# Optimization experiments

Hardware: AMD Instinct MI355X
Metric: run time of the kernel (lower is better)

The kernel has to match this reference:

```python
"""Hybrid bidirectional encoder layer (post-norm DeepNorm), applied with shared weights to two request groups.

Inputs:  x_prompt (BATCH, SEQ, D_MODEL), x_sample (DEC_BATCH, DEC_SEQ, D_MODEL), per-layer weights with leading DEPTH axis.
Outputs: (y_prompt (BATCH, SEQ, D_MODEL), y_sample (DEC_BATCH, DEC_SEQ, D_MODEL)).

Per layer:
  proj = x @ w_in, columns partitioned into [diff-attn q | diff-attn k | diff-attn v | win q | win k | win v | gate_a | gate_b]
  branch A: differential attention (8 heads, two softmax maps per head, learned lambda, per-head RMSNorm, ALiBi)
  branch B: windowed GQA (16 q heads / 4 kv heads, |t-s| <= 128, learned per-head sink logit, ALiBi), banded blocks
  mix = (sigmoid(gate_a) * (A @ w_br_a) + sigmoid(gate_b) * (B @ w_br_b)) @ w_out
  x = LayerNorm(alpha * x + mix);  x = LayerNorm(alpha * x + relu(x @ w_ff1 + b_ff1)^2 @ w_ff2 + b_ff2)
"""
import math
import jax, jax.numpy as jnp
from jax import lax
import numpy as np

D_MODEL = 1024
BATCH = 8
SEQ = 8192
DEPTH = 1
DEC_BATCH = 2
DEC_SEQ = 16384

DA_HEADS = 8
DA_HEAD_DIM = 64
DA_Q = DA_HEADS * 2 * DA_HEAD_DIM
DA_K = DA_HEADS * 2 * DA_HEAD_DIM
DA_V = DA_HEADS * 2 * DA_HEAD_DIM
WG_HEADS = 16
WG_KV_HEADS = 4
WG_HEAD_DIM = 64
WG_Q = WG_HEADS * WG_HEAD_DIM
WG_KV = WG_KV_HEADS * WG_HEAD_DIM
WINDOW = 128
BLOCK = 128
N_BRANCH = 2
GATE_COLS = N_BRANCH * D_MODEL
IN_COLS = DA_Q + DA_K + DA_V + WG_Q + 2 * WG_KV + GATE_COLS
IN_SPLITS = (DA_Q, DA_Q + DA_K, DA_Q + DA_K + DA_V, DA_Q + DA_K + DA_V + WG_Q,
             DA_Q + DA_K + DA_V + WG_Q + WG_KV, DA_Q + DA_K + DA_V + WG_Q + 2 * WG_KV)
D_FF = 4 * D_MODEL
DEEPNORM_ALPHA = (2.0 * DEPTH) ** 0.25
DEEPNORM_BETA = (8.0 * DEPTH) ** -0.25
LN_EPS = 1e-5
NEG_BIG = -1e30


def alibi_slopes(n_heads):
    return jnp.asarray(2.0 ** (-8.0 * np.arange(1, n_heads + 1) / n_heads), dtype=jnp.float32)


def layer_norm(x, g, b):
    xf = x.astype(jnp.float32)
    mu = jnp.mean(xf, axis=-1, keepdims=True)
    xc = xf - mu
    var = jnp.mean(xc * xc, axis=-1, keepdims=True)
    return (xc * lax.rsqrt(var + LN_EPS) * g.astype(jnp.float32) + b.astype(jnp.float32)).astype(x.dtype)


def diff_attention(q, k, v, lam, lam_init, subln_g):
    """q, k: (B, S, H, 2, dh); v: (B, S, H, 2*dh). Dense bidirectional, swept in 128-query blocks."""
    B, S, H, _, dh = q.shape
    nb = S // BLOCK
    scale = dh ** -0.5
    slopes = alibi_slopes(H)
    kpos = jnp.arange(S, dtype=jnp.float32)
    qb = q.reshape(B, nb, BLOCK, H, 2, dh).transpose(1, 0, 2, 3, 4, 5)

    def one_block(args):
        i, qi = args
        qpos = (i * BLOCK + jnp.arange(BLOCK)).astype(jnp.float32)
        bias = -slopes[:, None, None] * jnp.abs(qpos[:, None] - kpos[None, :])
        s = jnp.einsum('bqhcd,bkhcd->bchqk', qi, k).astype(jnp.float32) * scale + bias
        p = jax.nn.softmax(s, axis=-1)
        a = p[:, 0] - lam * p[:, 1]
        return jnp.einsum('bhqk,bkhe->bqhe', a.astype(v.dtype), v)

    o = lax.map(one_block, (jnp.arange(nb), qb))
    o = o.transpose(1, 0, 2, 3, 4).reshape(B, S, H, 2 * dh)
    of = o.astype(jnp.float32)
    of = of * lax.rsqrt(jnp.mean(of * of, axis=-1, keepdims=True) + LN_EPS)
    of = of * subln_g.astype(jnp.float32) * (1.0 - lam_init)
    return of.astype(v.dtype).reshape(B, S, H * 2 * dh)


def window_attention(q, k, v, sink):
    """q: (B, S, H, dh); k, v: (B, S, G, dh). Each token attends to |t-s| <= WINDOW, plus a per-head sink logit."""
    B, S, H, dh = q.shape
    G = k.shape[2]
    R = H // G
    nb = S // BLOCK
    scale = dh ** -0.5
    qb = q.reshape(B, nb, BLOCK, G, R, dh)
    pad = ((0, 0), (BLOCK, BLOCK), (0, 0), (0, 0))

    def bands(t):
        tp = jnp.pad(t, pad).reshape(B, nb + 2, BLOCK, G, dh)
        return jnp.concatenate([tp[:, :-2], tp[:, 1:-1], tp[:, 2:]], axis=2)

    kb = bands(k)
    vb = bands(v)
    qi = jnp.arange(BLOCK)
    kj = jnp.arange(3 * BLOCK)
    rel = qi[:, None] - kj[None, :] + BLOCK
    dist = jnp.abs(rel).astype(jnp.float32)
    spos = jnp.arange(nb)[:, None] * BLOCK - BLOCK + kj[None, :]
    valid = (jnp.abs(rel) <= WINDOW)[None] & ((spos >= 0) & (spos < S))[:, None, :]
    slopes = alibi_slopes(H).reshape(G, R)
    s = jnp.einsum('bnqgrd,bnkgd->bngrqk', qb, kb).astype(jnp.float32) * scale
    s = s - slopes[:, :, None, None] * dist
    s = jnp.where(valid[None, :, None, None], s, NEG_BIG)
    sk = sink.astype(jnp.float32).reshape(G, R)[None, None, :, :, None, None]
    m = jnp.maximum(jnp.max(s, axis=-1, keepdims=True), sk)
    e = jnp.exp(s - m)
    p = e / (jnp.sum(e, axis=-1, keepdims=True) + jnp.exp(sk - m))
    o = jnp.einsum('bngrqk,bnkgd->bnqgrd', p.astype(v.dtype), vb)
    return o.reshape(B, S, H * dh)


def encoder_layer(x, l, w_in, b_gate, lam_q1, lam_k1, lam_q2, lam_k2, subln_g, sink_logit,
                  w_br_a, w_br_b, w_out, ln1_g, ln1_b, w_ff1, b_ff1, w_ff2, b_ff2, ln2_g, ln2_b):
    B, S, _ = x.shape
    proj = jnp.einsum('bsd,de->bse', x, w_in)
    da_q, da_k, da_v, wg_q, wg_k, wg_v, g_ab = jnp.split(proj, IN_SPLITS, axis=-1)

    lam_init = 0.8 - 0.6 * math.exp(-0.3 * l)
    lam = (jnp.exp(jnp.sum(lam_q1.astype(jnp.float32) * lam_k1.astype(jnp.float32)))
           - jnp.exp(jnp.sum(lam_q2.astype(jnp.float32) * lam_k2.astype(jnp.float32))) + lam_init)
    o_a = diff_attention(da_q.reshape(B, S, DA_HEADS, 2, DA_HEAD_DIM),
                         da_k.reshape(B, S, DA_HEADS, 2, DA_HEAD_DIM),
                         da_v.reshape(B, S, DA_HEADS, 2 * DA_HEAD_DIM),
                         lam, lam_init, subln_g)

    o_b = window_attention(wg_q.reshape(B, S, WG_HEADS, WG_HEAD_DIM),
                           wg_k.reshape(B, S, WG_KV_HEADS, WG_HEAD_DIM),
                           wg_v.reshape(B, S, WG_KV_HEADS, WG_HEAD_DIM),
                           sink_logit)

    gates = jax.nn.sigmoid(g_ab.astype(jnp.float32) + b_gate.astype(jnp.float32)).astype(x.dtype)
    g_a, g_b = jnp.split(gates, 2, axis=-1)
    merged = g_a * jnp.einsum('bse,ed->bsd', o_a, w_br_a) + g_b * jnp.einsum('bse,ed->bsd', o_b, w_br_b)
    mix = jnp.einsum('bsd,de->bse', merged, w_out)
    x = layer_norm(DEEPNORM_ALPHA * x + mix, ln1_g, ln1_b)

    h = jax.nn.relu(jnp.einsum('bsd,df->bsf', x, w_ff1) + b_ff1)
    f = jnp.einsum('bsf,fd->bsd', h * h, w_ff2) + b_ff2
    return layer_norm(DEEPNORM_ALPHA * x + f, ln2_g, ln2_b)


def setup_inputs(seed: int = 0) -> dict:
    key = jax.random.key(seed)
    ks = jax.random.split(key, 24)
    nrm = jax.random.normal
    f32 = jnp.float32
    col_scale = jnp.concatenate([
        jnp.ones((DA_Q + DA_K,), f32),
        jnp.full((DA_V,), DEEPNORM_BETA, f32),
        jnp.ones((WG_Q + WG_KV,), f32),
        jnp.full((WG_KV,), DEEPNORM_BETA, f32),
        jnp.ones((GATE_COLS,), f32)])
    w_in = nrm(ks[2], (DEPTH, D_MODEL, IN_COLS), f32) * (D_MODEL ** -0.5) * col_scale
    return {
        "x_prompt": nrm(ks[0], (BATCH, SEQ, D_MODEL), f32),
        "x_sample": nrm(ks[1], (DEC_BATCH, DEC_SEQ, D_MODEL), f32),
        "w_in": w_in,
        "b_gate": 0.02 * nrm(ks[3], (DEPTH, GATE_COLS), f32),
        "lam_q1": 0.1 * nrm(ks[4], (DEPTH, DA_HEAD_DIM), f32),
        "lam_k1": 0.1 * nrm(ks[5], (DEPTH, DA_HEAD_DIM), f32),
        "lam_q2": 0.1 * nrm(ks[6], (DEPTH, DA_HEAD_DIM), f32),
        "lam_k2": 0.1 * nrm(ks[7], (DEPTH, DA_HEAD_DIM), f32),
        "subln_g": 1.0 + 0.02 * nrm(ks[8], (DEPTH, 2 * DA_HEAD_DIM), f32),
        "sink_logit": 0.5 * nrm(ks[9], (DEPTH, WG_HEADS), f32),
        "w_br_a": nrm(ks[10], (DEPTH, DA_HEADS * 2 * DA_HEAD_DIM, D_MODEL), f32) * ((DA_HEADS * 2 * DA_HEAD_DIM) ** -0.5) * DEEPNORM_BETA,
        "w_br_b": nrm(ks[11], (DEPTH, WG_Q, D_MODEL), f32) * (WG_Q ** -0.5) * DEEPNORM_BETA,
        "w_out": nrm(ks[12], (DEPTH, D_MODEL, D_MODEL), f32) * (D_MODEL ** -0.5) * DEEPNORM_BETA,
        "ln1_g": 1.0 + 0.02 * nrm(ks[13], (DEPTH, D_MODEL), f32),
        "ln1_b": 0.02 * nrm(ks[14], (DEPTH, D_MODEL), f32),
        "w_ff1": nrm(ks[15], (DEPTH, D_MODEL, D_FF), f32) * (D_MODEL ** -0.5) * DEEPNORM_BETA,
        "b_ff1": 0.02 * nrm(ks[16], (DEPTH, D_FF), f32),
        "w_ff2": nrm(ks[17], (DEPTH, D_FF, D_MODEL), f32) * (D_FF ** -0.5) * DEEPNORM_BETA,
        "b_ff2": 0.02 * nrm(ks[18], (DEPTH, D_MODEL), f32),
        "ln2_g": 1.0 + 0.02 * nrm(ks[19], (DEPTH, D_MODEL), f32),
        "ln2_b": 0.02 * nrm(ks[20], (DEPTH, D_MODEL), f32),
    }


def reference(x_prompt, x_sample, w_in, b_gate, lam_q1, lam_k1, lam_q2, lam_k2, subln_g, sink_logit,
              w_br_a, w_br_b, w_out, ln1_g, ln1_b, w_ff1, b_ff1, w_ff2, b_ff2, ln2_g, ln2_b):
    def run(x):
        for l in range(DEPTH):
            x = encoder_layer(x, l, w_in[l], b_gate[l], lam_q1[l], lam_k1[l], lam_q2[l], lam_k2[l],
                              subln_g[l], sink_logit[l], w_br_a[l], w_br_b[l], w_out[l],
                              ln1_g[l], ln1_b[l], w_ff1[l], b_ff1[l], w_ff2[l], b_ff2[l], ln2_g[l], ln2_b[l])
        return x

    y_prompt = run(x_prompt)
    y_sample = run(x_sample)
    return (y_prompt, y_sample)
```

## Files before the change

### kernel.hip

```cpp
#include <hip/hip_runtime.h>
#include <hip/hip_cooperative_groups.h>
#include <cstdio>
#include <cstdint>
namespace cg = cooperative_groups;

namespace pg8 {
#define PG8_LAS __attribute__((address_space(3)))
typedef unsigned short bf16_t;
typedef short bf16x8 __attribute__((ext_vector_type(8)));
typedef float f32x4 __attribute__((ext_vector_type(4)));
typedef unsigned u32x4 __attribute__((ext_vector_type(4)));
constexpr int BM = 256, BK = 64, HALF = 128, HTB = HALF * BK * 2  , STAGE_BYTES = 8 * HTB, NXCD = 8, WGM = 8;

__host__ __device__ __forceinline__ int lds_byte(int r, int c) { const int st = (r >> 4) * 2 + (c >> 5), rr = r & 15, cc = c & 31, ob = rr * 64 + cc * 2; return st * 1024 + (ob ^ (((ob >> 9) & 1) << 5)); }
__host__ __device__ __forceinline__ void stage_rc(int b, int& R, int& C) { const int st = b / 1024, sb = b % 1024, swz = sb ^ (((sb >> 9) & 1) << 5); R = (st >> 1) * 16 + swz / 64; C = (st & 1) * 32 + (swz % 64) / 2; }
__host__ __device__ __forceinline__ int perm32(int rho) { const int n = rho >> 4, i = rho & 15; return 8 * (i >> 2) + 4 * n + (i & 3); }

struct Unit { int pm, pn; };
struct Gemm { const bf16_t* A; const bf16_t* Bt; int M, N, K, lda, ldb; };

struct StaticOrder {
    int nM, nN, nwg, G, c;
    __host__ __device__ void init(int M, int N, int G_, int c_) { nM = M / BM; nN = N / BM; nwg = nM * nN; G = G_; c = c_; }
    __host__ __device__ bool next(int i, Unit& u) const {
// ... 313 lines not shown
    float l = 0.f;
    f32x16 o[4];
#pragma unroll
    for (int eb = 0; eb < 4; ++eb)
#pragma unroll
        for (int i = 0; i < 16; ++i) o[eb][i] = 0.f;
    const int kread = r * DKP + c * 128 + hh * 16;
    const int vreadr = (4 * hh + ((lane & 15) >> 2)) * 64 + ((lane >> 4) & 1) * 32 + (lane & 3) * 8;
    if (fast) {
        const float slope2 = -nslope2; const int qw0 = q0 + qsub * 32;
        typedef float f32x2 __attribute__((ext_vector_type(2)));
        constexpr int RK = 0, RV = 65536, RS = 16384;
        const int krow = 4 * wid + (lane >> 4);
        const bf16_t* kgd = Kp + (size_t)(rowbase + krow) * 1024 + h * 128 + (((lane & 15) ^ (krow & 15)) * 8);
        const bf16_t* vgd = Vp + (size_t)(rowbase + 16 * (wid & 3) + (lane >> 2)) * 1024 + h * 128 + ((wid >> 2) * 4 + (lane & 3)) * 8;
#define DF_DMA(g, l) __builtin_amdgcn_global_load_lds((const unsigned*)(g), (ATT_LAS unsigned*)(l), 16, 0, 0)
#define DF_DMAK(tt, slot) do { const bf16_t* g_ = kgd + (size_t)(tt) * 64 * 1024; const ldsp l_ = lds + RK + (slot) * RS + wid * 1024; DF_DMA(g_, l_); DF_DMA(g_ + 32 * 1024, l_ + 8192); } while (0)
#define DF_DMAV(tt, slot) do { const bf16_t* g_ = vgd + (size_t)(tt) * 64 * 1024; const ldsp l_ = lds + RV + (slot) * RS + wid * 1024; DF_DMA(g_, l_); DF_DMA(g_ + 64, l_ + 8192); } while (0)
#define DF_CF(i) ((float)(((i) & 3) + 8 * ((i) >> 2)))
#define DF_INIT(S0, S1, tt) do { const int tb_ = (tt) * 64; const float db_ = (float)(tb_ + 4 * hh - qpos); \
        if (tb_ + 63 < qw0 || tb_ > qw0 + 31) { const float a_ = (tb_ + 63 < qw0) ? slope2 : -slope2, bl_ = (tt) > thi ? -INFINITY : a_ * db_;   \
            _Pragma("unroll") for (int i = 0; i < 16; ++i) { S0[i] = __builtin_fmaf(a_, DF_CF(i), bl_); S1[i] = __builtin_fmaf(a_, DF_CF(i) + 32.f, bl_); } } \
        else { _Pragma("unroll") for (int i = 0; i < 16; ++i) { S0[i] = nslope2 * __builtin_fabsf(db_ + DF_CF(i)); S1[i] = nslope2 * __builtin_fabsf(db_ + DF_CF(i) + 32.f); } } } while (0)
#define DF_VLOAD(ARR, vb, eb) do { _Pragma("unroll") for (int kk = 0; kk < 4; ++kk) { const s16x4 lo_ = vtr((vb) + (eb) * 4096 + kk * 1024), hi_ = vtr((vb) + (eb) * 4096 + kk * 1024 + 512); \
        ARR[kk] = __builtin_shufflevector(lo_, hi_, 0, 1, 2, 3, 4, 5, 6, 7); } } while (0)
#define DF_SB() __builtin_amdgcn_sched_barrier(0)
#define DF_CL(tt) ((tt) < thi ? (tt) : thi)
        f32x2 l2 = {0.f, 0.f};
        const int n = thi - tlo + 1;
        int koff[4];
#pragma unroll
        for (int ks = 0; ks < 4; ++ks) koff[ks] = r * 256 + (((c * 8 + 2 * ks + hh) ^ (r & 15)) << 4);
        DF_DMAK(tlo, 0); DF_DMAV(tlo, 3);
        DF_DMAK(DF_CL(tlo + 1), 1); DF_DMAV(tlo, 0);
        DF_DMAK(DF_CL(tlo + 2), 2); DF_DMAV(DF_CL(tlo + 1), 1);
        f32x16 sa0, sa1, sb0, sb1; bf16x8 pf[4];
#pragma unroll
        for (int i = 0; i < 16; ++i) { sa0[i] = 0.f; sa1[i] = 0.f; }
        const int n2 = n + (n & 1);
#define DF_SGB(mask, cnt) __builtin_amdgcn_sched_group_barrier((mask), (cnt), 0)
#define DF_PIN(x) asm volatile("" : "+v"(x))
#define DF_STEP(SO0, SO1, SN0, SN1, jj) do { \
            const int T_ = tlo + (jj); \
              \
            asm volatile("s_waitcnt vmcnt(8)" ::: "memory"); __builtin_amdgcn_s_barrier(); asm volatile("" ::: "memory"); \
            DF_DMAK(DF_CL(T_ + 3), ((jj) + 3) & 3); DF_DMAV(DF_CL(T_ + 2), ((jj) + 2) & 3); \
            DF_INIT(SN0, SN1, T_); \
            const ldsp kb_ = lds + RK + ((jj) & 3) * RS; \
            const ldsp vb_ = lds + RV + (((jj) + 3) & 3) * RS + vreadr; \
            bf16x8 kf[8], vA[4], vB[4]; \
            _Pragma("unroll") for (int ks = 0; ks < 4; ++ks) { kf[2 * ks] = *(const ATT_LAS bf16x8*)(kb_ + koff[ks]); kf[2 * ks + 1] = *(const ATT_LAS bf16x8*)(kb_ + koff[ks] + 8192); } \
            DF_VLOAD(vA, vb_, 0); \
            DF_SB(); \
              \
            _Pragma("unroll") for (int ks = 0; ks < 4; ++ks) { SN0 = ATT_MFMA(kf[2 * ks], qf[ks], SN0); SN1 = ATT_MFMA(kf[2 * ks + 1], qf[ks], SN1); } \
            _Pragma("unroll") for (int i = 0; i < 8; ++i) { l2 += (f32x2){SO0[2 * i], SO0[2 * i + 1]}; l2 += (f32x2){SO1[2 * i], SO1[2 * i + 1]}; } \
            pf[0] = pack_frag(SO0, 0); pf[1] = pack_frag(SO0, 8); pf[2] = pack_frag(SO1, 0); pf[3] = pack_frag(SO1, 8); \
            DF_VLOAD(vB, vb_, 1); \
            _Pragma("unroll") for (int g_ = 0; g_ < 8; ++g_) { DF_SGB(0x008, 1); DF_SGB(0x100, 1); DF_SGB(0x002, 4); } \
            DF_SB(); \
              \
            _Pragma("unroll") for (int kk = 0; kk < 4; ++kk) o[0] = ATT_MFMA(vA[kk], pf[kk], o[0]); \
            _Pragma("unroll") for (int i = 0; i < 8; ++i) SN0[i] = __builtin_amdgcn_exp2f(SN0[i]); \
            DF_VLOAD(vA, vb_, 2); \
            _Pragma("unroll") for (int g_ = 0; g_ < 4; ++g_) { DF_SGB(0x008, 1); DF_SGB(0x400, 2); DF_SGB(0x100, 2); } \
            DF_PIN(SN0); DF_SB(); \
              \
            _Pragma("unroll") for (int kk = 0; kk < 4; ++kk) o[1] = ATT_MFMA(vB[kk], pf[kk], o[1]); \
            _Pragma("unroll") for (int i = 8; i < 16; ++i) SN0[i] = __builtin_amdgcn_exp2f(SN0[i]); \
            DF_VLOAD(vB, vb_, 3); \
            _Pragma("unroll") for (int g_ = 0; g_ < 4; ++g_) { DF_SGB(0x008, 1); DF_SGB(0x400, 2); DF_SGB(0x100, 2); } \
            DF_PIN(SN0); DF_SB(); \
              \
            _Pragma("unroll") for (int kk = 0; kk < 4; ++kk) o[2] = ATT_MFMA(vA[kk], pf[kk], o[2]); \
            _Pragma("unroll") for (int i = 0; i < 8; ++i) SN1[i] = __builtin_amdgcn_exp2f(SN1[i]); \
            _Pragma("unroll") for (int g_ = 0; g_ < 4; ++g_) { DF_SGB(0x008, 1); DF_SGB(0x400, 2); } \
            DF_PIN(SN1); DF_SB(); \
              \
            _Pragma("unroll") for (int kk = 0; kk < 4; ++kk) o[3] = ATT_MFMA(vB[kk], pf[kk], o[3]); \
            _Pragma("unroll") for (int i = 8; i < 16; ++i) SN1[i] = __builtin_amdgcn_exp2f(SN1[i]); \
            _Pragma("unroll") for (int g_ = 0; g_ < 4; ++g_) { DF_SGB(0x008, 1); DF_SGB(0x400, 2); } \
            DF_PIN(SN1); DF_SB(); \
        } while (0)
        for (int j = 0; j < n2; j += 2) {
            DF_STEP(sa0, sa1, sb0, sb1, j);
            DF_STEP(sb0, sb1, sa0, sa1, j + 1);
        }
#undef DF_STEP
#undef DF_SGB
#undef DF_PIN
        asm volatile("s_waitcnt vmcnt(0)" ::: "memory"); __builtin_amdgcn_s_barrier(); asm volatile("" ::: "memory");
#pragma unroll
        for (int i = 0; i < 8; ++i) { l2 += (f32x2){sa0[2 * i], sa0[2 * i + 1]}; l2 += (f32x2){sa1[2 * i], sa1[2 * i + 1]}; }
        pf[0] = pack_frag(sa0, 0); pf[1] = pack_frag(sa0, 8); pf[2] = pack_frag(sa1, 0); pf[3] = pack_frag(sa1, 8);
        { const ldsp vb_ = lds + RV + ((n2 - 1) & 3) * RS + vreadr;
#pragma unroll
          for (int eb = 0; eb < 4; ++eb)
#pragma unroll
              for (int kk = 0; kk < 4; ++kk) { const s16x4 lo_ = vtr(vb_ + eb * 4096 + kk * 1024), hi_ = vtr(vb_ + eb * 4096 + kk * 1024 + 512);
                  o[eb] = ATT_MFMA(__builtin_shufflevector(lo_, hi_, 0, 1, 2, 3, 4, 5, 6, 7), pf[kk], o[eb]); } }
        l = l2.x + l2.y;
        __syncthreads();
#undef DF_DMA
#undef DF_DMAK
#undef DF_DMAV
#undef DF_CF
#undef DF_INIT
#undef DF_VLOAD
#undef DF_SB
#undef DF_CL
    } else {
    u32x4 sk0, sk1, sv0, sv1;
    const int kl0 = kl0r, kl1 = kl1r, vl0 = DKBUF + vl0r, vl1 = DKBUF + vl1r, vread = DKBUF + vreadr;
    float m = -1e30f;
    { const size_t go = (size_t)tlo * 64 * 1024;
      sk0 = *(const u32x4*)(kg + go); sk1 = *(const u32x4*)(kg + go + 32 * 1024); sv0 = *(const u32x4*)(vg + go); sv1 = *(const u32x4*)(vg + go + 32 * 1024); }
    *(ATT_LAS u32x4*)(lds + kl0) = sk0; *(ATT_LAS u32x4*)(lds + kl1) = sk1; *(ATT_LAS u32x4*)(lds + vl0) = sv0; *(ATT_LAS u32x4*)(lds + vl1) = sv1;
    __syncthreads();
    for (int t = tlo; t <= thi; ++t) {
        const int bsel = (t - tlo) & 1;
        const ldsp cur = lds + bsel * DBUF;
        const bool more = (t < thi);
        if (more) { const size_t go = (size_t)(t + 1) * 64 * 1024;
            sk0 = *(const u32x4*)(kg + go); sk1 = *(const u32x4*)(kg + go + 32 * 1024); sv0 = *(const u32x4*)(vg + go); sv1 = *(const u32x4*)(vg + go + 32 * 1024); }
        f32x16 s0, s1;
#pragma unroll
        for (int i = 0; i < 16; ++i) { s0[i] = 0.f; s1[i] = 0.f; }
#pragma unroll
        for (int ks = 0; ks < 4; ++ks) {
            const bf16x8 k0 = *(const ATT_LAS bf16x8*)(cur + kread + ks * 32);
            const bf16x8 k1 = *(const ATT_LAS bf16x8*)(cur + kread + 32 * DKP + ks * 32);
            s0 = ATT_MFMA(k0, qf[ks], s0); s1 = ATT_MFMA(k1, qf[ks], s1);
        }
        const float dbase = (float)(t * 64 + 4 * hh - qpos);
        float mx = -1e30f;
#pragma unroll
        for (int i = 0; i < 16; ++i) { const float d0 = dbase + (float)((i & 3) + 8 * (i >> 2));
            s0[i] = __builtin_fmaf(nslope2, __builtin_fabsf(d0), s0[i]); s1[i] = __builtin_fmaf(nslope2, __builtin_fabsf(d0 + 32.f), s1[i]);
            mx = fmaxf(mx, fmaxf(s0[i], s1[i])); }
        mx = fmaxf(mx, __shfl_xor(mx, 32));
        if (__any(mx > m)) { const float mn = fmaxf(m, mx), al = __builtin_amdgcn_exp2f(m - mn); m = mn; l *= al;
#pragma unroll
            for (int eb = 0; eb < 4; ++eb) o[eb] *= al; }
        float rs = 0.f;
#pragma unroll
        for (int i = 0; i < 16; ++i) { s0[i] = __builtin_amdgcn_exp2f(s0[i] - m); s1[i] = __builtin_amdgcn_exp2f(s1[i] - m); rs += s0[i] + s1[i]; }
        l += rs;
        bf16x8 pf[4]; pf[0] = pack_frag(s0, 0); pf[1] = pack_frag(s0, 8); pf[2] = pack_frag(s1, 0); pf[3] = pack_frag(s1, 8);
#pragma unroll
        for (int eb = 0; eb < 4; ++eb)
#pragma unroll
            for (int kk = 0; kk < 4; ++kk) {
                const s16x4 lo = vtr(cur + vread + eb * 4096 + kk * 1024), hi = vtr(cur + vread + eb * 4096 + kk * 1024 + 512);
                const bf16x8 vf = __builtin_shufflevector(lo, hi, 0, 1, 2, 3, 4, 5, 6, 7);
                o[eb] = ATT_MFMA(vf, pf[kk], o[eb]);
            }
        if (more) { const ldsp nx = lds + (bsel ^ 1) * DBUF;
            *(ATT_LAS u32x4*)(nx + kl0) = sk0; *(ATT_LAS u32x4*)(nx + kl1) = sk1; *(ATT_LAS u32x4*)(nx + vl0) = sv0; *(ATT_LAS u32x4*)(nx + vl1) = sv1; }
        __syncthreads();
    }
    }
    l += __shfl_xor(l, 32);
    const float inv = 1.f / l;
    ATT_LAS float* X = (ATT_LAS float*)(lds + DXOFF) + qsub * 4096 + lane;
    if (c == 1) {
#pragma unroll
        for (int eb = 0; eb < 4; ++eb)
#pragma unroll
            for (int i = 0; i < 16; ++i) X[(eb * 16 + i) * 64] = o[eb][i] * inv;
    }
    __syncthreads();
    if (c == 0) {
        float ss = 0.f;
#pragma unroll
        for (int eb = 0; eb < 4; ++eb)
#pragma unroll
            for (int i = 0; i < 16; ++i) { const float v = o[eb][i] * inv - lam * X[(eb * 16 + i) * 64]; o[eb][i] = v; ss += v * v; }
        ss += __shfl_xor(ss, 32);
        const float rn = 0.8f * __builtin_amdgcn_rsqf(ss * (1.f / 128.f) + LN_EPS);
        bf16_t* orow = Op + (size_t)(rowbase + qpos) * 1024 + h * 128 + 4 * hh;
#pragma unroll
        for (int eb = 0; eb < 4; ++eb)
#pragma unroll
            for (int g4 = 0; g4 < 4; ++g4) { const int e0 = eb * 32 + 8 * g4;
                const float4 gv = *(const float4*)(subln_g + e0 + 4 * hh);
                u32x2 w; w.x = pg8::pk_bf16(o[eb][4 * g4] * rn * gv.x, o[eb][4 * g4 + 1] * rn * gv.y); w.y = pg8::pk_bf16(o[eb][4 * g4 + 2] * rn * gv.z, o[eb][4 * g4 + 3] * rn * gv.w);
                *(u32x2*)(orow + e0) = w; }
    }
    __syncthreads();
}

constexpr int WKP = 144;
constexpr int WKBUF = 64 * WKP, WVBUF = 64 * 128, WBUF = WKBUF + WVBUF;

__device__ __forceinline__ void win_unit(ldsp lds, const bf16_t* Qp, const bf16_t* Kp, const bf16_t* Vp, bf16_t* Op,
                                         long rowbase, int S, int g, int qblk, const float* __restrict__ sink) {
    int tid_ = threadIdx.x; asm volatile("" : "+v"(tid_));
    const int tid = tid_, lane = tid & 63, r = lane & 31, hh = lane >> 5;
    const int wid = __builtin_amdgcn_readfirstlane(tid >> 6), hq = g * 4 + (wid & 3);
    const int q0 = qblk * 64, qw0 = q0 + (wid >> 2) * 32, qpos = qw0 + r;
    const float nslope2 = -LOG2E * __builtin_amdgcn_exp2f(-0.5f * (float)(hq + 1));
    bf16x8 qf[4];
    { const bf16_t* qptr = Qp + (size_t)(rowbase + qpos) * 1024 + hq * 64 + hh * 8;
#pragma unroll
      for (int ks = 0; ks < 4; ++ks) qf[ks] = *(const bf16x8*)(qptr + ks * 16); }
    const int skey = tid >> 3, sch = tid & 7;
    const bf16_t* kg = Kp + (size_t)(rowbase + skey) * 256 + g * 64 + sch * 8;
    const bf16_t* vg = Vp + (size_t)(rowbase + skey) * 256 + g * 64 + sch * 8;
    const int kl = skey * WKP + sch * 16, vl = WKBUF + voff(skey, sch);
    const int NT = S / 64;
    int tlo = q0 / 64 - 2; if (tlo < 0) tlo = 0;
    int thi = q0 / 64 + 2; if (thi > NT - 1) thi = NT - 1;
    u32x4 sk, sv;
    sk = *(const u32x4*)(kg + (size_t)tlo * 64 * 256); sv = *(const u32x4*)(vg + (size_t)tlo * 64 * 256);
    *(ATT_LAS u32x4*)(lds + kl) = sk; *(ATT_LAS u32x4*)(lds + vl) = sv;
    __syncthreads();
    float m = -1e30f, l = 0.f;
    f32x16 o[2];
#pragma unroll
    for (int eb = 0; eb < 2; ++eb)
#pragma unroll
        for (int i = 0; i < 16; ++i) o[eb][i] = 0.f;
    const int kread = r * WKP + hh * 16;
    const int vread = WKBUF + (4 * hh + ((lane & 15) >> 2)) * 64 + ((lane >> 4) & 1) * 32 + (lane & 3) * 8;
    for (int t = tlo; t <= thi; ++t) {
        const int b = (t - tlo) & 1;
        const ldsp cur = lds + b * WBUF;
        const bool more = (t < thi);
        if (more) { const size_t go = (size_t)(t + 1) * 64 * 256; sk = *(const u32x4*)(kg + go); sv = *(const u32x4*)(vg + go); }
        const bool active = (t * 64 + 63 >= qw0 - 128) && (t * 64 <= qw0 + 31 + 128);
        if (active) {
            f32x16 s0, s1;
#pragma unroll
            for (int i = 0; i < 16; ++i) { s0[i] = 0.f; s1[i] = 0.f; }
#pragma unroll
            for (int ks = 0; ks < 4; ++ks) {
                const bf16x8 k0 = *(const ATT_LAS bf16x8*)(cur + kread + ks * 32);
                const bf16x8 k1 = *(const ATT_LAS bf16x8*)(cur + kread + 32 * WKP + ks * 32);
                s0 = ATT_MFMA(k0, qf[ks], s0); s1 = ATT_MFMA(k1, qf[ks], s1);
            }
            const float dbase = (float)(t * 64 + 4 * hh - qpos);
            float mx = -INFINITY;
#pragma unroll
            for (int i = 0; i < 16; ++i) { const float d0 = __builtin_fabsf(dbase + (float)((i & 3) + 8 * (i >> 2))), d1 = __builtin_fabsf(dbase + (float)(32 + (i & 3) + 8 * (i >> 2)));
                s0[i] = d0 <= 128.f ? __builtin_fmaf(nslope2, d0, s0[i]) : -INFINITY; s1[i] = d1 <= 128.f ? __builtin_fmaf(nslope2, d1, s1[i]) : -INFINITY;
                mx = fmaxf(mx, fmaxf(s0[i], s1[i])); }
            mx = fmaxf(mx, __shfl_xor(mx, 32));
            if (__any(mx > m)) { const float mn = fmaxf(m, mx), al = __builtin_amdgcn_exp2f(m - mn); m = mn; l *= al;
#pragma unroll
                for (int eb = 0; eb < 2; ++eb) o[eb] *= al; }
            float rs = 0.f;
#pragma unroll
            for (int i = 0; i < 16; ++i) { s0[i] = __builtin_amdgcn_exp2f(s0[i] - m); s1[i] = __builtin_amdgcn_exp2f(s1[i] - m); rs += s0[i] + s1[i]; }
            l += rs;
            bf16x8 pf[4]; pf[0] = pack_frag(s0, 0); pf[1] = pack_frag(s0, 8); pf[2] = pack_frag(s1, 0); pf[3] = pack_frag(s1, 8);
#pragma unroll
            for (int eb = 0; eb < 2; ++eb)
#pragma unroll
                for (int kk = 0; kk < 4; ++kk) {
                    const s16x4 lo = vtr(cur + vread + eb * 4096 + kk * 1024), hi = vtr(cur + vread + eb * 4096 + kk * 1024 + 512);
                    const bf16x8 vf = __builtin_shufflevector(lo, hi, 0, 1, 2, 3, 4, 5, 6, 7);
                    o[eb] = ATT_MFMA(vf, pf[kk], o[eb]);
                }
        }
        if (more) { const ldsp nx = lds + (b ^ 1) * WBUF; *(ATT_LAS u32x4*)(nx + kl) = sk; *(ATT_LAS u32x4*)(nx + vl) = sv; }
        __syncthreads();
    }
    l += __shfl_xor(l, 32);
    const float sk2 = sink[hq] * LOG2E, mf = fmaxf(m, sk2), sc = __builtin_amdgcn_exp2f(m - mf);
    const float inv = sc / (l * sc + __builtin_amdgcn_exp2f(sk2 - mf));
    bf16_t* orow = Op + (size_t)(rowbase + qpos) * 1024 + hq * 64 + 4 * hh;
#pragma unroll
    for (int eb = 0; eb < 2; ++eb)
#pragma unroll
        for (int g4 = 0; g4 < 4; ++g4) { const int e0 = eb * 32 + 8 * g4;
            u32x2 w; w.x = pg8::pk_bf16(o[eb][4 * g4] * inv, o[eb][4 * g4 + 1] * inv); w.y = pg8::pk_bf16(o[eb][4 * g4 + 2] * inv, o[eb][4 * g4 + 3] * inv);
            *(u32x2*)(orow + e0) = w; }
}
}

#define LAS __attribute__((address_space(3)))
typedef unsigned short bf16;
typedef unsigned v4u __attribute__((ext_vector_type(4)));
typedef float f32x4 __attribute__((ext_vector_type(4)));
constexpr int NWAVES = 8;
constexpr int T_P = 8 * 8192, T_S = 2 * 16384, T_ALL = T_P + T_S;
constexpr int DM = 1024, DFF = 4096, IN_COLS = 6656, QKV_COLS = 4608, GATE_COLS = 2048;
constexpr float DN_ALPHA = 1.189207115002721f;
constexpr float LN_EPS = 1e-5f;
constexpr int LDS_BYTES = 147456;
static_assert(att::D_LDS <= LDS_BYTES && pg8::STAGE_BYTES <= LDS_BYTES, "LDS map");
constexpr size_t WS_WIN = 0;
constexpr size_t WS_WBRA = WS_WIN + (size_t)IN_COLS * DM * 2;
constexpr size_t WS_WBRB = WS_WBRA + (size_t)DM * DM * 2;
constexpr size_t WS_WOUT = WS_WBRB + (size_t)DM * DM * 2;
constexpr size_t WS_WFF1 = WS_WOUT + (size_t)DM * DM * 2;
constexpr size_t WS_WFF2 = WS_WFF1 + (size_t)DFF * DM * 2;
constexpr size_t WS_BIG = WS_WFF2 + (size_t)DFF * DM * 2;
constexpr size_t PLANE = (size_t)T_ALL * DM * 2;
constexpr size_t WS_PA = WS_BIG, WS_PB = WS_PA + PLANE, WS_PC = WS_PB + PLANE, WS_PD = WS_PC + PLANE;
constexpr size_t WS_TAIL = WS_PD + PLANE;
constexpr size_t WS_PE = WS_TAIL, WS_PF = WS_PE + (size_t)T_ALL * 256 * 2;
constexpr size_t WS_CTL = WS_TAIL + PLANE;
constexpr size_t WS_END = WS_CTL + 8192;
constexpr int LDS_CTL = 135168;
static_assert(att::D_LDS <= LDS_CTL && LDS_CTL + 16 <= 147456, "LDS ctl word");

__device__ __forceinline__ unsigned f2bf(float f) { unsigned u = __builtin_bit_cast(unsigned, f); return (u + 0x7fffu + ((u >> 16) & 1u)) >> 16; }
__device__ __forceinline__ unsigned pk2(float lo, float hi) { return f2bf(lo) | (f2bf(hi) << 16); }
__device__ __forceinline__ float wave_sum(float v) {
#pragma unroll
    for (int o = 1; o < 64; o <<= 1) v += __shfl_xor(v, o);
    return v;
}
__device__ __forceinline__ void p0_transpose_item(const float* W, int K, int N, bf16* WT, LAS float* scr, int item, int lane) {
    const int nblk = N / 32, kb = item / nblk, nb = item % nblk, k0 = 64 * kb, n0 = 32 * nb;
#pragma unroll 8
    for (int i = 0; i < 32; ++i) { const int kk = 2 * i + (lane >> 5); scr[kk * 33 + (lane & 31)] = W[(size_t)(k0 + kk) * N + n0 + (lane & 31)]; }
    asm volatile("s_waitcnt lgkmcnt(0)" ::: "memory");
    const int c = lane & 7;
#pragma unroll
    for (int j = 0; j < 4; ++j) { const int n = (lane >> 3) + 8 * j; const LAS float* s = scr + (8 * c) * 33 + n;
        v4u o; o.x = pk2(s[0 * 33], s[1 * 33]); o.y = pk2(s[2 * 33], s[3 * 33]); o.z = pk2(s[4 * 33], s[5 * 33]); o.w = pk2(s[6 * 33], s[7 * 33]);
        *(v4u*)(WT + (size_t)(n0 + n) * K + k0 + 8 * c) = o; }
    asm volatile("s_waitcnt lgkmcnt(0)" ::: "memory");
}
template <bool WITH_BF16> __device__ __forceinline__ void ln_rows(float* Z, bf16* Zb, const float* __restrict__ gam, const float* __restrict__ bet, int gw, int NGW, int lane) {
    f32x4 gv[4], bv[4];
#pragma unroll
    for (int j = 0; j < 4; ++j) { gv[j] = *((const f32x4*)gam + 64 * j + lane); bv[j] = *((const f32x4*)bet + 64 * j + lane); }
    for (int m = gw; m < T_ALL; m += NGW) {
        f32x4* zr = (f32x4*)(Z + (size_t)m * DM) + lane;
        f32x4 v[4]; float s = 0.f;
#pragma unroll
        for (int j = 0; j < 4; ++j) { v[j] = zr[64 * j]; s += (v[j].x + v[j].y) + (v[j].z + v[j].w); }
        const float mean = wave_sum(s) * (1.f / DM); float s2 = 0.f;
#pragma unroll
        for (int j = 0; j < 4; ++j) { v[j] = v[j] - mean; s2 += (v[j].x * v[j].x + v[j].y * v[j].y) + (v[j].z * v[j].z + v[j].w * v[j].w); }
        const float rstd = 1.f / sqrtf(wave_sum(s2) * (1.f / DM) + LN_EPS);
#pragma unroll
        for (int j = 0; j < 4; ++j) { const f32x4 y = v[j] * rstd * gv[j] + bv[j]; zr[64 * j] = y;
            if (WITH_BF16) { unsigned long long* o8 = (unsigned long long*)(Zb + (size_t)m * DM) + lane;
                o8[64 * j] = (unsigned long long)pk2(y.x, y.y) | ((unsigned long long)pk2(y.z, y.w) << 32); } }
    }
}

struct Args { const float* in[21]; float* out; unsigned char* ws; };

__global__ void __launch_bounds__(NWAVES * 64) fwd_megakernel(Args a) {
    extern __shared__ __attribute__((aligned(16))) unsigned char lds_raw[];
    cg::grid_group grid = cg::this_grid();
    LAS unsigned char* lds = (LAS unsigned char*)lds_raw;
    const int tid = threadIdx.x, lane = tid & 63, wave = __builtin_amdgcn_readfirstlane(tid >> 6);
    const int G = gridDim.x, bx = blockIdx.x;
    const int vcu = (G % 8 == 0) ? (bx % 8) * (G / 8) + bx / 8 : bx;
    const int gw = vcu * NWAVES + wave, NGW = G * NWAVES;
    unsigned char* ws = a.ws;
    bf16* WinT = (bf16*)(ws + WS_WIN); bf16* WbraT = (bf16*)(ws + WS_WBRA); bf16* WbrbT = (bf16*)(ws + WS_WBRB); bf16* WoutT = (bf16*)(ws + WS_WOUT);
    bf16* Wff1T = (bf16*)(ws + WS_WFF1); bf16* Wff2T = (bf16*)(ws + WS_WFF2);
    bf16* PA = (bf16*)(ws + WS_PA); bf16* PB = (bf16*)(ws + WS_PB); bf16* PC = (bf16*)(ws + WS_PC); bf16* PD = (bf16*)(ws + WS_PD);
    bf16* PE = (bf16*)(ws + WS_PE); bf16* PF = (bf16*)(ws + WS_PF);
    bf16* GM = PB;
    bf16* HB = PA;
    bf16* X1B = (bf16*)(ws + WS_TAIL);
    bf16* XB = (bf16*)a.out;
    float* OUT = a.out;

    unsigned* ctl = (unsigned*)(ws + WS_CTL);
    {
        if (bx == 0) for (int i = tid; i < 2048; i += NWAVES * 64) ctl[i] = 0u;
        LAS float* scr = (LAS float*)(lds + wave * 16384);
        constexpr int I_IN = (DM / 64) * (IN_COLS / 32), I_SQ = (DM / 64) * (DM / 32), I_F1 = (DM / 64) * (DFF / 32), I_F2 = (DFF / 64) * (DM / 32);
        constexpr int NITEMS = I_IN + 3 * I_SQ + I_F1 + I_F2;
        for (int it = gw; it < NITEMS; it += NGW) {
            int r = it;
            if (r < I_IN) { p0_transpose_item(a.in[2], DM, IN_COLS, WinT, scr, r, lane); continue; } r -= I_IN;
            if (r < I_SQ) { p0_transpose_item(a.in[10], DM, DM, WbraT, scr, r, lane); continue; } r -= I_SQ;
            if (r < I_SQ) { p0_transpose_item(a.in[11], DM, DM, WbrbT, scr, r, lane); continue; } r -= I_SQ;
            if (r < I_SQ) { p0_transpose_item(a.in[12], DM, DM, WoutT, scr, r, lane); continue; } r -= I_SQ;
            if (r < I_F1) { p0_transpose_item(a.in[15], DM, DFF, Wff1T, scr, r, lane); continue; } r -= I_F1;
            p0_transpose_item(a.in[17], DFF, DM, Wff2T, scr, r, lane);
        }
        const size_t n8 = (size_t)T_ALL * DM / 8, np8 = (size_t)T_P * DM / 8;
        for (size_t i = (size_t)vcu * (NWAVES * 64) + tid; i < n8; i += (size_t)G * (NWAVES * 64)) {
            const float* src = i < np8 ? a.in[0] + i * 8 : a.in[1] + (i - np8) * 8;
            const f32x4 v0 = *(const f32x4*)src, v1 = *(const f32x4*)(src + 4);
            v4u o; o.x = pk2(v0.x, v0.y); o.y = pk2(v0.z, v0.w); o.z = pk2(v1.x, v1.y); o.w = pk2(v1.z, v1.w);
            *(v4u*)(XB + i * 8) = o;
        }
    }
    grid.sync();

    {
        pg8::Gemm g{XB, WinT, T_ALL, QKV_COLS, DM, DM, DM}; pg8::StaticOrder S; S.init(T_ALL, QKV_COLS, G, bx);
        pg8::EpiQKV E{PA, PB, PC, PD, PE, PF, att::QSCALE, ctl};
        pg8::gemm_phase<pg8::EpiQKV, pg8::StaticOrder, true, true>(lds, g, S, E);
    }
    grid.sync();

    {
        float s1 = 0.f, s2 = 0.f;
        for (int i = 0; i < 64; ++i) { s1 += a.in[4][i] * a.in[5][i]; s2 += a.in[6][i] * a.in[7][i]; }
        const float lam = __expf(s1) - __expf(s2) + 0.2f;
        volatile LAS int* bcast = (volatile LAS int*)(lds + LDS_CTL);
        for (int qi = 0; qi < 8; ++qi) {
            const int x = (bx + qi) & 7;
            for (;;) {
                if (tid == 0) bcast[0] = (int)atomicAdd(ctl + 1024 + 64 * x, 1u);
                __syncthreads();
                const int i = __builtin_amdgcn_readfirstlane(bcast[0]);
                __syncthreads();
                if (i >= 768) break;
                const int si = i >> 5, w = i & 31, gi = si / 3, j = si - 3 * gi, h = 7 - gi, cs = (x + h) & 7;
                if (j == 0) { const int b = cs >> 2, part = cs & 3;
                    att::diff_unit(lds, PA, PB, PC, PA, (long)T_P + (long)b * 16384, 16384, h, part * 32 + w, lam, a.in[8], ctl + (8 + b) * 64); }
                else { const int cp = cs + 8 * (j - 1), b = cp >> 1, part = cp & 1;
                    att::diff_unit(lds, PA, PB, PC, PA, (long)b * 8192, 8192, h, part * 32 + w, lam, a.in[8], ctl + b * 64); }
            }
        }
        for (int it = vcu; it < 6144; it += G) {
            if (it < 4096) { const int b = it / (4 * 128), g = (it / 128) % 4, qb = it % 128;
                att::win_unit(lds, PD, PE, PF, PD, (long)b * 8192, 8192, g, qb, a.in[9]); }
            else { const int i2 = it - 4096; const int b = i2 / (4 * 256), g = (i2 / 256) % 4, qb = i2 % 256;
                att::win_unit(lds, PD, PE, PF, PD, (long)T_P + (long)b * 16384, 16384, g, qb, a.in[9]); }
        }
    }
    grid.sync();

    {
        pg8::Gemm g{XB, WinT + (size_t)QKV_COLS * DM, T_ALL, GATE_COLS, DM, DM, DM}; pg8::StaticOrder S; S.init(T_ALL, GATE_COLS, G, bx);
        pg8::EpiGate E{GM, a.in[3]};
        pg8::gemm_phase<pg8::EpiGate, pg8::StaticOrder, true, true>(lds, g, S, E);
    }
    grid.sync();

    {
        pg8::Gemm g{PA, WbraT, T_ALL, DM, DM, DM, DM}; pg8::StaticOrder S; S.init(T_ALL, DM, G, bx);
        pg8::EpiBranch<false> E{GM};
        pg8::gemm_phase<pg8::EpiBranch<false>, pg8::StaticOrder, true, true>(lds, g, S, E);
    }
    __syncthreads();
    {
        pg8::Gemm g{PD, WbrbT, T_ALL, DM, DM, DM, DM}; pg8::StaticOrder S; S.init(T_ALL, DM, G, bx);
        pg8::EpiBranch<true> E{GM};
        pg8::gemm_phase<pg8::EpiBranch<true>, pg8::StaticOrder, true, true>(lds, g, S, E);
    }
    grid.sync();

    {
        pg8::Gemm g{GM, WoutT, T_ALL, DM, DM, 2048, DM}; pg8::StaticOrder S; S.init(T_ALL, DM, G, bx);
        pg8::EpiRes E{a.in[0], a.in[1], T_P, OUT, nullptr, DN_ALPHA};
        pg8::gemm_phase<pg8::EpiRes, pg8::StaticOrder, true, true>(lds, g, S, E);
    }
    grid.sync();

    ln_rows<true>(OUT, X1B, a.in[13], a.in[14], gw, NGW, lane);
    grid.sync();

    {
        pg8::Gemm g{X1B, Wff1T, T_ALL, DFF, DM, DM, DM}; pg8::StaticOrder S; S.init(T_ALL, DFF, G, bx);
        pg8::EpiFF1 E{HB, a.in[16]};
        pg8::gemm_phase<pg8::EpiFF1, pg8::StaticOrder, true, true>(lds, g, S, E);
    }
    grid.sync();

    {
        pg8::Gemm g{HB, Wff2T, T_ALL, DM, DFF, DFF, DFF}; pg8::StaticOrder S; S.init(T_ALL, DM, G, bx);
        pg8::EpiRes E{OUT, OUT, 1 << 30, OUT, a.in[18], DN_ALPHA};
        pg8::gemm_phase<pg8::EpiRes, pg8::StaticOrder, true, true>(lds, g, S, E);
    }
    grid.sync();

    ln_rows<false>(OUT, nullptr, a.in[19], a.in[20], gw, NGW, lane);
}

extern "C" void kernel_launch(void* const* d_in, const int* in_sizes, int n_in, void* d_out, int out_size, void* d_ws, size_t ws_size, hipStream_t stream) {
    static int grid = 0;
    if (grid == 0) {
        if (n_in != 21 || out_size != T_ALL * DM || ws_size < WS_END) { fprintf(stderr, "kernel_launch: unexpected shapes (n_in %d, out %d, ws %zu < %zu)\n", n_in, out_size, ws_size, (size_t)WS_END); grid = -1; return; }
        int dev = 0, cus = 0, per_cu = 0;
        (void)hipGetDevice(&dev);
        (void)hipDeviceGetAttribute(&cus, hipDeviceAttributeMultiprocessorCount, dev);
        (void)hipFuncSetAttribute((const void*)fwd_megakernel, hipFuncAttributeMaxDynamicSharedMemorySize, LDS_BYTES);
        if (hipOccupancyMaxActiveBlocksPerMultiprocessor(&per_cu, (const void*)fwd_megakernel, NWAVES * 64, LDS_BYTES) != hipSuccess || per_cu < 1) per_cu = 1;
        (void)hipGetLastError();
        if (cus <= 0) cus = 256;
        grid = cus * per_cu;
    }
    if (grid < 0) return;
    Args a{};
    for (int i = 0; i < 21; ++i) a.in[i] = (const float*)d_in[i];
    a.out = (float*)d_out; a.ws = (unsigned char*)d_ws;
    void* args[] = {&a};
    hipError_t e = hipLaunchCooperativeKernel((const void*)fwd_megakernel, dim3(grid), dim3(NWAVES * 64), args, LDS_BYTES, stream);
    if (e != hipSuccess) fprintf(stderr, "cooperative launch failed: %s (grid %d)\n", hipGetErrorString(e), grid);
}
```

Baseline: 7.918 ms.

## Replace cooperative grid syncs with hierarchical per-XCD atomic barrier

Adds a two-level barrier in which blocks first arrive on a per-XCD counter, then one leader per XCD arrives on a top-level counter before releasing its local group through a generation word. All grid.sync calls after the weight-transpose phase are replaced by this barrier. The aim is to cut cross-die atomic traffic and the latency of each of the nine grid-wide barriers. In exchange it adds hand-written release/acquire fences, a spin timeout fallback, and extra control words in the workspace, with some risk of subtle ordering bugs.

```diff
diff --git a/kernel.hip b/kernel.hip
--- a/kernel.hip
+++ b/kernel.hip
@@ -639,7 +639,7 @@
 constexpr size_t WS_TAIL = WS_PD + PLANE;
 constexpr size_t WS_PE = WS_TAIL, WS_PF = WS_PE + (size_t)T_ALL * 256 * 2;
 constexpr size_t WS_CTL = WS_TAIL + PLANE;
-constexpr size_t WS_END = WS_CTL + 8192;
+constexpr size_t WS_END = WS_CTL + 8192 + 16384;
 constexpr int LDS_CTL = 135168;
 static_assert(att::D_LDS <= LDS_CTL && LDS_CTL + 16 <= 147456, "LDS ctl word");
 
@@ -680,6 +680,74 @@
             if (WITH_BF16) { unsigned long long* o8 = (unsigned long long*)(Zb + (size_t)m * DM) + lane;
                 o8[64 * j] = (unsigned long long)pk2(y.x, y.y) | ((unsigned long long)pk2(y.z, y.w) << 32); } }
     }
+}
+
+#define XB_TMO      128
+#define XB_XCNT(j)  (256  + 64 * (j))
+#define XB_XSUB(j)  (1280 + 64 * (j))
+#define XB_XGEN(j)  (2304 + 64 * (j))
+#define XB_TOP      3328
+#define XB_TOPGEN   3392
+#define XCD_BAR_WORDS 3456
+#define XB_SPIN_CAP (1u << 18)
+
+__device__ __forceinline__ unsigned xb_ld(unsigned* p)              { return __hip_atomic_load(p, __ATOMIC_RELAXED, __HIP_MEMORY_SCOPE_AGENT); }
+__device__ __forceinline__ unsigned xb_add(unsigned* p, unsigned v) { return __hip_atomic_fetch_add(p, v, __ATOMIC_RELAXED, __HIP_MEMORY_SCOPE_AGENT); }
+__device__ __forceinline__ unsigned xb_xcc_id() { return (unsigned)__builtin_amdgcn_s_getreg((3 << 11) | 20) & 0xFu; }
+#define XB_SPIN(cond, bar) do { unsigned _sp = 0; while (cond) { __builtin_amdgcn_s_sleep(1); \
+    if ((++_sp & 255u) == 0u) { if (xb_ld(&(bar)[XB_TMO])) break; if (_sp > XB_SPIN_CAP) { atomicAdd(&(bar)[XB_TMO], 1u); break; } } } } while (0)
+
+struct XcdBarrier {
+    unsigned* bar; unsigned x;
+    volatile LAS unsigned* st;
+};
+
+__device__ __forceinline__ XcdBarrier xcd_barrier_post(unsigned* bar, volatile LAS unsigned* st) {
+    XcdBarrier b; b.bar = bar; b.x = xb_xcc_id(); b.st = st;
+    if (threadIdx.x == 0) (void)xb_add(&bar[XB_XCNT(b.x)], 1u);
+    return b;
+}
+__device__ __forceinline__ void xcd_barrier_complete(unsigned* bar, unsigned x, unsigned& nloc, unsigned& nx) {
+    const unsigned G = gridDim.x * gridDim.y * gridDim.z;
+    unsigned sum, cnt, mine, sp = 0u;
+    for (;;) {
+        sum = 0u; cnt = 0u; mine = 0u;
+#pragma unroll
+        for (unsigned j = 0; j < 16; ++j) { const unsigned c = xb_ld(&bar[XB_XCNT(j)]); sum += c; cnt += (c > 0u) ? 1u : 0u; mine = (j == x) ? c : mine; }
+        if (sum == G) break;
+        __builtin_amdgcn_s_sleep(1);
+        if ((++sp & 255u) == 0u) { if (xb_ld(&bar[XB_TMO])) break; if (sp > XB_SPIN_CAP) { atomicAdd(&bar[XB_TMO], 1u); break; } }
+    }
+    nloc = mine > 0u ? mine : 1u; nx = cnt > 0u ? cnt : 1u;
+}
+
+__device__ __forceinline__ void xcd_barrier(const XcdBarrier& b) {
+    asm volatile("s_waitcnt vmcnt(0)" ::: "memory");
+    __syncthreads();
+    if (threadIdx.x == 0) {
+        unsigned* bar = b.bar;
+        __builtin_amdgcn_s_waitcnt(0);
+        unsigned nloc = b.st[0], nx = b.st[1];
+        if (nloc == 0u) { xcd_barrier_complete(bar, b.x, nloc, nx); b.st[0] = nloc; b.st[1] = nx; }
+        const unsigned old = xb_add(&bar[XB_XSUB(b.x)], 1u);
+        const unsigned gen = old / nloc;
+        if (old + 1u == (gen + 1u) * nloc) {
+            __builtin_amdgcn_fence(__ATOMIC_RELEASE, "agent");
+            asm volatile("s_waitcnt vmcnt(0)" ::: "memory");
+            const unsigned og = xb_add(&bar[XB_TOP], 1u);
+            const unsigned tg = og / nx;
+            if (og + 1u == (tg + 1u) * nx) xb_add(&bar[XB_TOPGEN], 1u);
+            else XB_SPIN(xb_ld(&bar[XB_TOPGEN]) == tg, bar);
+            __builtin_amdgcn_fence(__ATOMIC_ACQUIRE, "agent");
+            xb_add(&bar[XB_XGEN(b.x)], 1u);
+            asm volatile("s_waitcnt vmcnt(0)" ::: "memory");
+        } else {
+            XB_SPIN(xb_ld(&bar[XB_XGEN(b.x)]) == gen, bar);
+            __builtin_amdgcn_fence(__ATOMIC_ACQUIRE, "agent");
+            asm volatile("s_waitcnt vmcnt(0)" ::: "memory");
+        }
+    }
+    __syncthreads();
 }
 
 struct Args { const float* in[21]; float* out; unsigned char* ws; };
@@ -693,6 +761,8 @@
     const int vcu = (G % 8 == 0) ? (bx % 8) * (G / 8) + bx / 8 : bx;
     const int gw = vcu * NWAVES + wave, NGW = G * NWAVES;
     unsigned char* ws = a.ws;
+    if (tid < 2) ((volatile LAS unsigned*)(lds + LDS_CTL + 16))[tid] = 0u;
+    __syncthreads();
     bf16* WinT = (bf16*)(ws + WS_WIN); bf16* WbraT = (bf16*)(ws + WS_WBRA); bf16* WbrbT = (bf16*)(ws + WS_WBRB); bf16* WoutT = (bf16*)(ws + WS_WOUT);
     bf16* Wff1T = (bf16*)(ws + WS_WFF1); bf16* Wff2T = (bf16*)(ws + WS_WFF2);
     bf16* PA = (bf16*)(ws + WS_PA); bf16* PB = (bf16*)(ws + WS_PB); bf16* PC = (bf16*)(ws + WS_PC); bf16* PD = (bf16*)(ws + WS_PD);
@@ -705,7 +775,7 @@
 
     unsigned* ctl = (unsigned*)(ws + WS_CTL);
     {
-        if (bx == 0) for (int i = tid; i < 2048; i += NWAVES * 64) ctl[i] = 0u;
+        if (bx == 0) for (int i = tid; i < 2048 + XCD_BAR_WORDS; i += NWAVES * 64) ctl[i] = 0u;
         LAS float* scr = (LAS float*)(lds + wave * 16384);
         constexpr int I_IN = (DM / 64) * (IN_COLS / 32), I_SQ = (DM / 64) * (DM / 32), I_F1 = (DM / 64) * (DFF / 32), I_F2 = (DFF / 64) * (DM / 32);
         constexpr int NITEMS = I_IN + 3 * I_SQ + I_F1 + I_F2;
@@ -727,13 +797,14 @@
         }
     }
     grid.sync();
+    const XcdBarrier xbar = xcd_barrier_post(ctl + 2048, (volatile LAS unsigned*)(lds + LDS_CTL + 16));
 
     {
         pg8::Gemm g{XB, WinT, T_ALL, QKV_COLS, DM, DM, DM}; pg8::StaticOrder S; S.init(T_ALL, QKV_COLS, G, bx);
         pg8::EpiQKV E{PA, PB, PC, PD, PE, PF, att::QSCALE, ctl};
         pg8::gemm_phase<pg8::EpiQKV, pg8::StaticOrder, true, true>(lds, g, S, E);
     }
-    grid.sync();
+    xcd_barrier(xbar);
 
     {
         float s1 = 0.f, s2 = 0.f;
@@ -762,14 +833,14 @@
                 att::win_unit(lds, PD, PE, PF, PD, (long)T_P + (long)b * 16384, 16384, g, qb, a.in[9]); }
         }
     }
-    grid.sync();
+    xcd_barrier(xbar);
 
     {
         pg8::Gemm g{XB, WinT + (size_t)QKV_COLS * DM, T_ALL, GATE_COLS, DM, DM, DM}; pg8::StaticOrder S; S.init(T_ALL, GATE_COLS, G, bx);
         pg8::EpiGate E{GM, a.in[3]};
         pg8::gemm_phase<pg8::EpiGate, pg8::StaticOrder, true, true>(lds, g, S, E);
     }
-    grid.sync();
+    xcd_barrier(xbar);
 
     {
         pg8::Gemm g{PA, WbraT, T_ALL, DM, DM, DM, DM}; pg8::StaticOrder S; S.init(T_ALL, DM, G, bx);
@@ -782,31 +853,31 @@
         pg8::EpiBranch<true> E{GM};
         pg8::gemm_phase<pg8::EpiBranch<true>, pg8::StaticOrder, true, true>(lds, g, S, E);
     }
-    grid.sync();
+    xcd_barrier(xbar);
 
     {
         pg8::Gemm g{GM, WoutT, T_ALL, DM, DM, 2048, DM}; pg8::StaticOrder S; S.init(T_ALL, DM, G, bx);
         pg8::EpiRes E{a.in[0], a.in[1], T_P, OUT, nullptr, DN_ALPHA};
         pg8::gemm_phase<pg8::EpiRes, pg8::StaticOrder, true, true>(lds, g, S, E);
     }
-    grid.sync();
+    xcd_barrier(xbar);
 
     ln_rows<true>(OUT, X1B, a.in[13], a.in[14], gw, NGW, lane);
-    grid.sync();
+    xcd_barrier(xbar);
 
     {
         pg8::Gemm g{X1B, Wff1T, T_ALL, DFF, DM, DM, DM}; pg8::StaticOrder S; S.init(T_ALL, DFF, G, bx);
         pg8::EpiFF1 E{HB, a.in[16]};
         pg8::gemm_phase<pg8::EpiFF1, pg8::StaticOrder, true, true>(lds, g, S, E);
     }
-    grid.sync();
+    xcd_barrier(xbar);
 
     {
         pg8::Gemm g{HB, Wff2T, T_ALL, DM, DFF, DFF, DFF}; pg8::StaticOrder S; S.init(T_ALL, DM, G, bx);
         pg8::EpiRes E{OUT, OUT, 1 << 30, OUT, a.in[18], DN_ALPHA};
         pg8::gemm_phase<pg8::EpiRes, pg8::StaticOrder, true, true>(lds, g, S, E);
     }
-    grid.sync();
+    xcd_barrier(xbar);
 
     ln_rows<false>(OUT, nullptr, a.in[19], a.in[20], gw, NGW, lane);
 }
```

New measurement: 7.776 ms. No clear change (-1.8%).
